# Performance work log

Measured on AMD Instinct MI355X. Metric: run time of the kernel, lower is better.

The kernel has to match this reference:

```python
import math
import jax, jax.numpy as jnp
from jax import lax

D_MODEL = 2048
BATCH = 4
SEQ = 2048
DEPTH = 2
DEC_BATCH = 128
DEC_SEQ = 4

D_MIX = 2 * D_MODEL
W_A = D_MIX // 2
S5_CH = 16
S5_GROUPS = W_A // S5_CH
S5_P = 64
W_S = D_MIX - W_A
SSD_HEADDIM = 64
SSD_HEADS = W_S // SSD_HEADDIM
SSD_GROUPS = 8
SSD_N = 128
CONV_K = 4
CONV_DIM = W_S + 2 * SSD_GROUPS * SSD_N
IN_COLS = 2 * W_A + CONV_DIM + W_S + SSD_HEADS
SSD_CHUNK = 128
EPS = 1e-5
DT_MIN = 1e-3
DT_MAX = 1e-1
LAMBDA_RE_MAX = -1e-4


def rmsnorm(x, w):
    xf = x.astype(jnp.float32)
    y = xf * lax.rsqrt(jnp.mean(xf * xf, axis=-1, keepdims=True) + EPS)
    return (y * w.astype(jnp.float32)).astype(x.dtype)


def s5_branch(u, h0_re, h0_im, lam_re, lam_im, log_step, b_re, b_im, c_re, c_im, d):
    f32 = jnp.float32
    bsz, L, _ = u.shape
    lr = jnp.minimum(lam_re.astype(f32), LAMBDA_RE_MAX)
    li = lam_im.astype(f32)
    step = jnp.exp(log_step.astype(f32))[:, None]
    mag = jnp.exp(lr * step)
    ab_re = mag * jnp.cos(li * step)
    ab_im = mag * jnp.sin(li * step)
    den = lr * lr + li * li
    nr = ab_re - 1.0
    g_re = (nr * lr + ab_im * li) / den
    g_im = (ab_im * lr - nr * li) / den
    br = b_re.astype(f32)
    bi = b_im.astype(f32)
    bb_re = g_re[..., None] * br - g_im[..., None] * bi
    bb_im = g_re[..., None] * bi + g_im[..., None] * br
    uf = u.astype(f32)
    ug = uf.reshape(bsz, L, S5_GROUPS, S5_CH)
    bu_re = jnp.einsum("blgc,gpc->lbgp", ug, bb_re)
    bu_im = jnp.einsum("blgc,gpc->lbgp", ug, bb_im)
    h0r = h0_re.astype(f32)
    h0i = h0_im.astype(f32)
    bu_re = bu_re.at[0].add(ab_re * h0r - ab_im * h0i)
    bu_im = bu_im.at[0].add(ab_re * h0i + ab_im * h0r)
    a_re = jnp.broadcast_to(ab_re, (L, 1, S5_GROUPS, S5_P))
    a_im = jnp.broadcast_to(ab_im, (L, 1, S5_GROUPS, S5_P))

    def combine(e1, e2):
        a1r, a1i, b1r, b1i = e1
        a2r, a2i, b2r, b2i = e2
        return (a2r * a1r - a2i * a1i,
                a2r * a1i + a2i * a1r,
                a2r * b1r - a2i * b1i + b2r,
                a2r * b1i + a2i * b1r + b2i)

    _, _, hr, hi = lax.associative_scan(combine, (a_re, a_im, bu_re, bu_im), axis=0)
    y = (jnp.einsum("lbgp,gcp->blgc", hr, c_re.astype(f32))
         - jnp.einsum("lbgp,gcp->blgc", hi, c_im.astype(f32)))
    y = y.reshape(bsz, L, W_A) + d.astype(f32) * uf
    return y.astype(u.dtype), hr[-1], hi[-1]


def causal_conv(xbc, buf, w, b):
    L = xbc.shape[1]
    xp = jnp.concatenate([buf.astype(xbc.dtype), xbc], axis=1)
    out = b
    for k in range(CONV_K):
        out = out + xp[:, k:k + L] * w[k]
    return jax.nn.silu(out), xp[:, L:]


def segsum(a):
    T = a.shape[-1]
    cs = jnp.cumsum(a, axis=-1)
    diff = cs[..., :, None] - cs[..., None, :]
    mask = jnp.tril(jnp.ones((T, T), dtype=bool))
    return jnp.where(mask, diff, -jnp.inf)


def ssd_scan(x, dt, a, bm, cm, h0):
    f32 = jnp.float32
    bsz, L = x.shape[:2]
    T = math.gcd(L, SSD_CHUNK)
    nc = L // T
    R = SSD_HEADS // SSD_GROUPS
    xd = (x.astype(f32) * dt[..., None]).reshape(bsz, nc, T, SSD_GROUPS, R, SSD_HEADDIM)
    da = (dt * a).reshape(bsz, nc, T, SSD_GROUPS, R).transpose(0, 3, 4, 1, 2)
    bc = bm.astype(f32).reshape(bsz, nc, T, SSD_GROUPS, SSD_N)
    cc = cm.astype(f32).reshape(bsz, nc, T, SSD_GROUPS, SSD_N)
    da_cs = jnp.cumsum(da, axis=-1)
    decay = jnp.exp(segsum(da))
    cb = jnp.einsum("bctgn,bcsgn->bgcts", cc, bc)
    y_diag = jnp.einsum("bgcts,bgrcts,bcsgrp->bctgrp", cb, decay, xd)
    decay_states = jnp.exp(da_cs[..., -1:] - da_cs)
    states = jnp.einsum("bctgn,bgrct,bctgrp->bcgrpn", bc, decay_states, xd)
    h0r = h0.astype(f32).reshape(bsz, 1, SSD_GROUPS, R, SSD_HEADDIM, SSD_N)
    states = jnp.concatenate([h0r, states], axis=1)
    chunk_ends = jnp.pad(da_cs[..., -1], ((0, 0), (0, 0), (0, 0), (1, 0)))
    chunk_decay = jnp.exp(segsum(chunk_ends))
    states = jnp.einsum("bgrzc,bcgrpn->bzgrpn", chunk_decay, states)
    prev_states, final = states[:, :-1], states[:, -1]
    y_off = jnp.einsum("bctgn,bcgrpn,bgrct->bctgrp", cc, prev_states, jnp.exp(da_cs))
    y = (y_diag + y_off).reshape(bsz, L, SSD_HEADS, SSD_HEADDIM)
    return y, final.reshape(bsz, SSD_HEADS, SSD_HEADDIM, SSD_N)


def mixer_layer(x, s5_h_re, s5_h_im, ssd_h, conv_buf,
                norm_w, w_in, lam_re, lam_im, log_step, b_re, b_im, c_re, c_im, s5_d,
                glu_w, glu_b, s5_norm_w, conv_w, conv_b, dt_bias, a_log, ssd_d, ssd_norm_w, w_out):
    bsz, L, _ = x.shape
    f32 = jnp.float32
    h = rmsnorm(x, norm_w)
    proj = h @ w_in
    u_a, z_a, xbc, z_s, dt_raw = jnp.split(
        proj, [W_A, 2 * W_A, 2 * W_A + CONV_DIM, 2 * W_A + CONV_DIM + W_S], axis=-1)

    y_a, s5_re, s5_im = s5_branch(u_a, s5_h_re, s5_h_im, lam_re, lam_im, log_step,
                                  b_re, b_im, c_re, c_im, s5_d)
    g = jax.nn.gelu(y_a)
    y_a = g * jax.nn.sigmoid(g @ glu_w + glu_b)
    y_a = rmsnorm(y_a * jax.nn.silu(z_a), s5_norm_w).astype(x.dtype)

    xbc, conv_new = causal_conv(xbc, conv_buf, conv_w, conv_b)
    xs, bm, cm = jnp.split(xbc, [W_S, W_S + SSD_GROUPS * SSD_N], axis=-1)
    dt = jax.nn.softplus(dt_raw.astype(f32) + dt_bias.astype(f32))
    a = -jnp.exp(a_log.astype(f32))
    xs_h = xs.reshape(bsz, L, SSD_HEADS, SSD_HEADDIM)
    y_s, ssd_new = ssd_scan(xs_h, dt, a,
                            bm.reshape(bsz, L, SSD_GROUPS, SSD_N),
                            cm.reshape(bsz, L, SSD_GROUPS, SSD_N), ssd_h)
    y_s = y_s + ssd_d.astype(f32)[:, None] * xs_h.astype(f32)
    y_s = y_s.reshape(bsz, L, W_S) * jax.nn.silu(z_s.astype(f32))
    y_s = rmsnorm(y_s, ssd_norm_w).astype(x.dtype)

    out = jnp.concatenate([y_a, y_s], axis=-1) @ w_out
    sd = s5_h_re.dtype
    return (x + out, s5_re.astype(sd), s5_im.astype(sd),
            ssd_new.astype(ssd_h.dtype), conv_new.astype(conv_buf.dtype))


def setup_inputs(seed: int = 0) -> dict:
    key = jax.random.key(seed)
    ks = iter(jax.random.split(key, 40))
    f32 = jnp.float32

    def nrm(shape, s):
        return jax.random.normal(next(ks), shape, f32) * s

    x_prompt = nrm((BATCH, SEQ, D_MODEL), 1.0)
    x_sample = nrm((DEC_BATCH, DEC_SEQ, D_MODEL), 1.0)
    state_s5_re = nrm((DEPTH, DEC_BATCH, S5_GROUPS, S5_P), 0.3)
    state_s5_im = nrm((DEPTH, DEC_BATCH, S5_GROUPS, S5_P), 0.3)
    state_ssd = nrm((DEPTH, DEC_BATCH, SSD_HEADS, SSD_HEADDIM, SSD_N), 0.3)
    cache_conv = nrm((DEPTH, DEC_BATCH, CONV_K - 1, CONV_DIM), 1.0)

    norm_w = 1.0 + nrm((DEPTH, D_MODEL), 0.02)
    w_in = nrm((DEPTH, D_MODEL, IN_COLS), D_MODEL ** -0.5)
    n_idx = jnp.arange(S5_P, dtype=f32)
    s5_lambda_re = -0.5 + nrm((DEPTH, S5_GROUPS, S5_P), 0.01)
    s5_lambda_im = math.pi * n_idx + nrm((DEPTH, S5_GROUPS, S5_P), 0.01)
    s5_log_step = jax.random.uniform(next(ks), (DEPTH, S5_GROUPS), f32,
                                     math.log(DT_MIN), math.log(DT_MAX))
    s5_b_re = nrm((DEPTH, S5_GROUPS, S5_P, S5_CH), (2 * S5_CH) ** -0.5)
    s5_b_im = nrm((DEPTH, S5_GROUPS, S5_P, S5_CH), (2 * S5_CH) ** -0.5)
    s5_c_re = nrm((DEPTH, S5_GROUPS, S5_CH, S5_P), S5_P ** -0.5)
    s5_c_im = nrm((DEPTH, S5_GROUPS, S5_CH, S5_P), S5_P ** -0.5)
    s5_d = nrm((DEPTH, W_A), 1.0)
    s5_glu_w = nrm((DEPTH, W_A, W_A), W_A ** -0.5)
    s5_glu_b = nrm((DEPTH, W_A), 0.01)
    s5_norm_w = 1.0 + nrm((DEPTH, W_A), 0.02)
    conv_w = nrm((DEPTH, CONV_K, CONV_DIM), CONV_K ** -0.5)
    conv_b = nrm((DEPTH, CONV_DIM), 0.01)
    dt0 = jnp.exp(jax.random.uniform(next(ks), (DEPTH, SSD_HEADS), f32,
                                     math.log(DT_MIN), math.log(DT_MAX)))
    dt_bias = dt0 + jnp.log(-jnp.expm1(-dt0))
    a_log = jnp.log(jax.random.uniform(next(ks), (DEPTH, SSD_HEADS), f32, 1.0, 16.0))
    ssd_d = 1.0 + nrm((DEPTH, SSD_HEADS), 0.02)
    ssd_norm_w = 1.0 + nrm((DEPTH, W_S), 0.02)
    w_out = nrm((DEPTH, D_MIX, D_MODEL), D_MIX ** -0.5)
    final_norm_w = 1.0 + nrm((D_MODEL,), 0.02)
    return {
        "x_prompt": x_prompt, "x_sample": x_sample,
        "state_s5_re": state_s5_re, "state_s5_im": state_s5_im,
        "state_ssd": state_ssd, "cache_conv": cache_conv,
        "norm_w": norm_w, "w_in": w_in,
        "s5_lambda_re": s5_lambda_re, "s5_lambda_im": s5_lambda_im,
        "s5_log_step": s5_log_step, "s5_b_re": s5_b_re, "s5_b_im": s5_b_im,
        "s5_c_re": s5_c_re, "s5_c_im": s5_c_im, "s5_d": s5_d,
        "s5_glu_w": s5_glu_w, "s5_glu_b": s5_glu_b, "s5_norm_w": s5_norm_w,
        "conv_w": conv_w, "conv_b": conv_b, "dt_bias": dt_bias, "a_log": a_log,
        "ssd_d": ssd_d, "ssd_norm_w": ssd_norm_w, "w_out": w_out,
        "final_norm_w": final_norm_w,
    }


def reference(x_prompt, x_sample, state_s5_re, state_s5_im, state_ssd, cache_conv,
              norm_w, w_in, s5_lambda_re, s5_lambda_im, s5_log_step, s5_b_re, s5_b_im,
              s5_c_re, s5_c_im, s5_d, s5_glu_w, s5_glu_b, s5_norm_w,
              conv_w, conv_b, dt_bias, a_log, ssd_d, ssd_norm_w, w_out, final_norm_w):
    bp = x_prompt.shape[0]
    dtp = x_prompt.dtype
    z_s5 = jnp.zeros((bp, S5_GROUPS, S5_P), dtp)
    z_ssd = jnp.zeros((bp, SSD_HEADS, SSD_HEADDIM, SSD_N), dtp)
    z_conv = jnp.zeros((bp, CONV_K - 1, CONV_DIM), dtp)
    hp, hs = x_prompt, x_sample
    p_re, p_im, p_ssd, p_conv = [], [], [], []
    s_re, s_im, s_ssd, s_conv = [], [], [], []
    for l in range(DEPTH):
        lw = (norm_w[l], w_in[l], s5_lambda_re[l], s5_lambda_im[l], s5_log_step[l],
              s5_b_re[l], s5_b_im[l], s5_c_re[l], s5_c_im[l], s5_d[l],
              s5_glu_w[l], s5_glu_b[l], s5_norm_w[l], conv_w[l], conv_b[l],
              dt_bias[l], a_log[l], ssd_d[l], ssd_norm_w[l], w_out[l])
        hp, a1, a2, a3, a4 = mixer_layer(hp, z_s5, z_s5, z_ssd, z_conv, *lw)
        hs, b1, b2, b3, b4 = mixer_layer(hs, state_s5_re[l], state_s5_im[l],
                                         state_ssd[l], cache_conv[l], *lw)
        p_re.append(a1); p_im.append(a2); p_ssd.append(a3); p_conv.append(a4)
        s_re.append(b1); s_im.append(b2); s_ssd.append(b3); s_conv.append(b4)
    y_prompt = rmsnorm(hp, final_norm_w)
    y_sample = rmsnorm(hs, final_norm_w)
    return (y_prompt, y_sample,
            jnp.stack(p_re), jnp.stack(p_im), jnp.stack(p_ssd), jnp.stack(p_conv),
            jnp.stack(s_re), jnp.stack(s_im), jnp.stack(s_ssd), jnp.stack(s_conv))
```

## Files before the change

kernel.hip:

```cpp
#include <hip/hip_runtime.h>
#include <hip/hip_cooperative_groups.h>
#include <cstdio>
#include <cstdint>
namespace cg = cooperative_groups;

typedef unsigned short bf16_t;
typedef short bf16x8 __attribute__((ext_vector_type(8)));
typedef float f32x4 __attribute__((ext_vector_type(4)));
typedef float f32x2 __attribute__((ext_vector_type(2)));
typedef unsigned u32x4 __attribute__((ext_vector_type(4)));
typedef unsigned u32x2 __attribute__((ext_vector_type(2)));

constexpr int DM = 2048, MP = 8192, MS = 512, MT = MP + MS;
constexpr int SEQ = 2048, NB = 4, DB = 128, DSEQ = 4;
constexpr int INC = 10272, NPROJ = 10240, NPAD = 10368;
constexpr int WA = 2048, NG = 128, NP = 64, NCH = 16;
constexpr int NH = 32, HD = 64, SN = 128, CONVD = 4096;
constexpr float EPS = 1e-5f;

constexpr size_t al256(size_t x) { return (x + 255) & ~(size_t)255; }
constexpr size_t WS_WIN = 0;
constexpr size_t WS_WGLU = WS_WIN + al256((size_t)2 * NPAD * DM * 2);
constexpr size_t WS_WOUT = WS_WGLU + al256((size_t)2 * 2048 * 2048 * 2);
constexpr size_t WS_PROJ = WS_WOUT + al256((size_t)2 * 2048 * 4096 * 2);
// ... 71 lines not shown
    f32x4 v = {0.f, 0.f, 0.f, 0.f};
    if (n < N) { v = *(const f32x4*)(W + (size_t)k * N + n); if (sc0) v *= (k < 2048 ? sc0[k] : sc1[k - 2048]); }
    tl[(n4 + 0) * 65 + kk] = v.x; tl[(n4 + 1) * 65 + kk] = v.y; tl[(n4 + 2) * 65 + kk] = v.z; tl[(n4 + 3) * 65 + kk] = v.w;
  }
  __syncthreads();
  {
    const int n = tid >> 2, kc = (tid & 3) * 16;
    const float* s = tl + n * 65 + kc;
    u32x4 o0, o1;
    o0.x = pk2(s[0], s[1]); o0.y = pk2(s[2], s[3]); o0.z = pk2(s[4], s[5]); o0.w = pk2(s[6], s[7]);
    o1.x = pk2(s[8], s[9]); o1.y = pk2(s[10], s[11]); o1.z = pk2(s[12], s[13]); o1.w = pk2(s[14], s[15]);
    u32x4* dst = (u32x4*)(WT + (size_t)(n0 + n) * K + k0 + kc);
    dst[0] = o0; dst[1] = o1;
  }
  __syncthreads();
}

__device__ __forceinline__ void sincos_own(float ang, float& s, float& c) {
  const float k = rintf(ang * 0.15915494309189535f);
  float r = fmaf(-k, 6.28125f, ang); r = fmaf(-k, 1.9353071795864769e-3f, r);
  const float r2 = r * r;
  float ps = -1.f / 121645100408832000.f;
  ps = fmaf(ps, r2, 1.f / 355687428096000.f);
  ps = fmaf(ps, r2, -1.f / 1307674368000.f);
  ps = fmaf(ps, r2, 1.f / 6227020800.f);
  ps = fmaf(ps, r2, -1.f / 39916800.f);
  ps = fmaf(ps, r2, 1.f / 362880.f);
  ps = fmaf(ps, r2, -1.f / 5040.f);
  ps = fmaf(ps, r2, 1.f / 120.f);
  ps = fmaf(ps, r2, -1.f / 6.f);
  s = fmaf(ps * r2, r, r);
  float pc = 1.f / 2432902008176640000.f;
  pc = fmaf(pc, r2, -1.f / 6402373705728000.f);
  pc = fmaf(pc, r2, 1.f / 20922789888000.f);
  pc = fmaf(pc, r2, -1.f / 87178291200.f);
  pc = fmaf(pc, r2, 1.f / 479001600.f);
  pc = fmaf(pc, r2, -1.f / 3628800.f);
  pc = fmaf(pc, r2, 1.f / 40320.f);
  pc = fmaf(pc, r2, -1.f / 720.f);
  pc = fmaf(pc, r2, 1.f / 24.f);
  pc = fmaf(pc, r2, -0.5f);
  c = fmaf(pc, r2, 1.f);
}

__device__ __forceinline__ void s5_precompute(const Params& P, int l, int g, float* tl) {
  const int tid = opaque_tid();
  float* gre = tl; float* gim = tl + 64;
  if (tid < 64) {
    const int idx = (l * NG + g) * NP + tid;
    const float lr = fminf(P.lam_re[idx], -1e-4f), li = P.lam_im[idx];
    const float step = expf(P.log_step[l * NG + g]);
    const float mag = expf(lr * step);
    float sn, cs; sincos_own(li * step, sn, cs);
    const float abr = mag * cs, abi = mag * sn;
    const float den = lr * lr + li * li, nr = abr - 1.f;
    gre[tid] = (nr * lr + abi * li) / den;
    gim[tid] = (abi * lr - nr * li) / den;
    float* ab = (float*)(P.ws + WS_AB);
    ab[idx] = abr; ab[2 * NG * NP + idx] = abi;
  }
  __syncthreads();
  bf16_t* bbf = (bf16_t*)(P.ws + WS_BBF) + (size_t)(l * NG + g) * 8 * 64 * 8;
  const float* br = P.b_re + (size_t)(l * NG + g) * NP * NCH;
  const float* bi = P.b_im + (size_t)(l * NG + g) * NP * NCH;
  for (int j = 0; j < 16; ++j) {
    const int idx = tid * 16 + j, tile = idx >> 9, lane = (idx >> 3) & 63, e = idx & 7;
    const int pt = tile >> 1, part = tile & 1, p = pt * 16 + (lane & 15), q = lane >> 4, c = q * 8 + e;
    float v = 0.f;
    if (q < 2) { const float a = br[p * NCH + c], b = bi[p * NCH + c]; v = part == 0 ? gre[p] * a - gim[p] * b : gre[p] * b + gim[p] * a; }
    bbf[idx] = (bf16_t)(pk2(v, 0.f) & 0xffff);
  }
  bf16_t* ccf = (bf16_t*)(P.ws + WS_CCF) + (size_t)(l * NG + g) * 4 * 64 * 8;
  const float* cr = P.c_re + (size_t)(l * NG + g) * NCH * NP;
  const float* ci = P.c_im + (size_t)(l * NG + g) * NCH * NP;
  for (int j = 0; j < 8; ++j) {
    const int idx = tid * 8 + j, ks = idx >> 9, lane = (idx >> 3) & 63, e = idx & 7;
    const int c = lane & 15, q = lane >> 4, k = ks * 32 + q * 8 + e, p = k >> 1, part = k & 1;
    const float v = part == 0 ? cr[c * NP + p] : -ci[c * NP + p];
    ccf[idx] = (bf16_t)(pk2(v, 0.f) & 0xffff);
  }
  __syncthreads();
}

__device__ __forceinline__ void phase_prep(const Params& P, unsigned char* lds) {
  float* tl = (float*)(lds + 64);
  const int tid = opaque_tid(), lane = tid & 63, wave = tid >> 6;
  {
    float* ss = (float*)(P.ws + WS_SS);
    for (int i = blockIdx.x * 256 + tid; i < 8 * MT; i += gridDim.x * 256) ss[MT + i] = 0.f;
    if (blockIdx.x == 0 && tid < 64) ((int*)(P.ws + WS_CNT))[tid] = 0;
    if (blockIdx.x == 1) for (int i = tid; i < 2 * 2 * 34 * 16; i += 256) ((int*)(P.ws + WS_FLG))[i] = 0;
  }
  constexpr int T_WIN = 2 * 32 * (NPAD / 64), T_GLU = 2 * 32 * 32, T_OUT = 2 * 64 * 32, T_X = MT / 4, T_S5 = 2 * NG;
  constexpr int T_ALL = T_WIN + T_GLU + T_OUT + T_X + T_S5;
  for (int t = blockIdx.x; t < T_ALL; t += gridDim.x) {
    int r = t;
    if (r < T_WIN) { const int per = 32 * (NPAD / 64), l = r / per; transpose_tile(P.w_in + (size_t)l * DM * INC, DM, INC, (bf16_t*)(P.ws + WS_WIN) + (size_t)l * NPAD * DM, P.norm_w + l * DM, P.norm_w + l * DM, r % per, tl); continue; }
    r -= T_WIN;
    if (r < T_GLU) { const int per = 32 * 32, l = r / per; transpose_tile(P.glu_w + (size_t)l * 2048 * 2048, 2048, 2048, (bf16_t*)(P.ws + WS_WGLU) + (size_t)l * 2048 * 2048, nullptr, nullptr, r % per, tl); continue; }
    r -= T_GLU;
    if (r < T_OUT) { const int per = 64 * 32, l = r / per; transpose_tile(P.w_out + (size_t)l * 4096 * 2048, 4096, 2048, (bf16_t*)(P.ws + WS_WOUT) + (size_t)l * 2048 * 4096, P.s5_norm_w + l * 2048, P.ssd_norm_w + l * 2048, r % per, tl); continue; }
    r -= T_OUT;
    if (r < T_X) {
      const int row = r * 4 + wave;
      const float* src = row < MP ? P.x_prompt + (size_t)row * DM : P.x_sample + (size_t)(row - MP) * DM;
      bf16_t* dst = (bf16_t*)(P.ws + WS_XB) + (size_t)row * DM;
      float s = 0.f;
#pragma unroll
      for (int j = 0; j < 8; ++j) {
        const f32x4 v = *(const f32x4*)(src + (j * 64 + lane) * 4);
        s += v.x * v.x + v.y * v.y + v.z * v.z + v.w * v.w;
        u32x2 o; o.x = pk2(v.x, v.y); o.y = pk2(v.z, v.w);
        *(u32x2*)(dst + (j * 64 + lane) * 4) = o;
      }
      s = wave_sum(s);
      if (lane == 0) ((float*)(P.ws + WS_SS))[row] = s;
      continue;
    }
    r -= T_X;
    s5_precompute(P, r / NG, r % NG, tl);
  }
}

constexpr int G_IN = 0, G_GLU = 1, G_OUT = 2;

__device__ __forceinline__ bool gemm_unit_of(int v, int NT, int& pm, int& pn) {
  const int total = 34 * NT;
  if (v >= total) return false;
  const int ng = NT >> 3, rem = NT & 7;
  if (v < ng * 272) { const int pg = v / 272, w = v % 272; pm = w >> 3; pn = pg * 8 + (w & 7); }
  else { const int w = v - ng * 272; pm = w / rem; pn = ng * 8 + w % rem; }
  return true;
}


struct NextUnit { int kind; int l; int v; };
__device__ __forceinline__ int* panel_flag(const Params& P, int l, int kind, int pm);
__device__ __forceinline__ bool gemm_unit_of(int v, int NT, int& pm, int& pn);
__device__ __forceinline__ void gemm_operands(const Params& P, int mode, int l, const bf16_t*& A, const bf16_t*& Bt, int& ld) {
  if (mode == G_IN) { A = (const bf16_t*)(P.ws + WS_XB); Bt = (const bf16_t*)(P.ws + WS_WIN) + (size_t)l * NPAD * DM; ld = 2048; }
  else if (mode == G_GLU) { A = (const bf16_t*)(P.ws + WS_G); Bt = (const bf16_t*)(P.ws + WS_WGLU) + (size_t)l * 2048 * 2048; ld = 2048; }
  else { A = (const bf16_t*)(P.ws + WS_ACT); Bt = (const bf16_t*)(P.ws + WS_WOUT) + (size_t)l * 2048 * 4096; ld = 4096; }
}
__device__ __forceinline__ void next_decode(const Params& P, const NextUnit& nx, const bf16_t*& A, const bf16_t*& Bt, int& ld, int& pm, int& pn, const int*& flag) {
  if (nx.kind == 1) { gemm_operands(P, G_IN, nx.l, A, Bt, ld); gemm_unit_of(nx.v, 81, pm, pn); flag = nullptr; }
  else {
    const int v = nx.v, l = nx.l;
    if (v < 544) { gemm_unit_of(v, 16, pm, pn); gemm_operands(P, G_GLU, l, A, Bt, ld); flag = nullptr; }
    else if (v < 1088) { gemm_unit_of(v - 544, 16, pm, pn); gemm_operands(P, G_OUT, l, A, Bt, ld); flag = panel_flag(P, l, 0, pm); }
    else { gemm_unit_of(v - 1088, 81, pm, pn); gemm_operands(P, G_IN, l + 1, A, Bt, ld); flag = panel_flag(P, l, 1, pm); }
  }
}

template <int MODE>
__device__ __forceinline__ bool gemm_unit(const Params& P, int l, int pm, int pn, unsigned char* lds, int dummy, bool staged, const NextUnit& nx) {
  constexpr int K = MODE == G_OUT ? 4096 : 2048;
  constexpr int NK = K / 32;
  const bf16_t* A = MODE == G_IN ? (const bf16_t*)(P.ws + WS_XB) : MODE == G_GLU ? (const bf16_t*)(P.ws + WS_G) : (const bf16_t*)(P.ws + WS_ACT);
  const bf16_t* Bt = MODE == G_IN ? (const bf16_t*)(P.ws + WS_WIN) + (size_t)l * NPAD * DM
                   : MODE == G_GLU ? (const bf16_t*)(P.ws + WS_WGLU) + (size_t)l * 2048 * 2048
                                   : (const bf16_t*)(P.ws + WS_WOUT) + (size_t)l * 2048 * 4096;
  const int tid = opaque_tid(), lane = tid & 63, wave = tid >> 6, wr = wave >> 1, wc = wave & 1, fr = lane & 15, fq = lane >> 4;
  unsigned char* base = lds + 64;
  const int grow = tid >> 2, gch = (tid & 3) ^ ((((tid >> 2) >> 3) & 1) << 1);
  const bf16_t* Ag = A + (size_t)(pm * 256 + grow) * K + gch * 8;
  const bf16_t* Bg = Bt + (size_t)(pn * 128 + grow) * K + gch * 8;
  const int swz = (fq ^ ((fr >> 3) << 1)) << 4;
  const int a_rd = (wr * 128 + fr) * 64 + swz;
  const int b_rd = 16384 + (wc * 64 + fr) * 64 + swz;

  f32x4 acc[8][4];
#pragma unroll
  for (int mi = 0; mi < 8; ++mi)
#pragma unroll
    for (int ni = 0; ni < 4; ++ni) acc[mi][ni] = (f32x4){0.f, 0.f, 0.f, 0.f};

  auto stage_tile = [&](int kt, unsigned char* st) __attribute__((always_inline)) {
#pragma unroll
    for (int i = 0; i < 4; ++i) __builtin_amdgcn_global_load_lds((const unsigned*)(Ag + (size_t)i * 64 * K + kt * 32), (unsigned*)(st + (tid + i * 256) * 16), 16, 0, 0);
#pragma unroll
    for (int i = 0; i < 2; ++i) __builtin_amdgcn_global_load_lds((const unsigned*)(Bg + (size_t)i * 64 * K + kt * 32), (unsigned*)(st + 16384 + (tid + i * 256) * 16), 16, 0, 0);
  };
  if (!staged) stage_tile(0, base);
  __syncthreads();
  int* dec = (int*)(lds + 16);

  auto kstep = [&](int kt, bool last) __attribute__((always_inline)) {
    unsigned char* cur = base + (kt & 1) * 24576;
    unsigned char* nxt = base + ((kt & 1) ^ 1) * 24576;
    if (!last) stage_tile(kt + 1, nxt);
    else if (nx.kind && *dec) {
      const bf16_t *nA, *nB; int nld, npm, npn; const int* nflag;
      next_decode(P, nx, nA, nB, nld, npm, npn, nflag);
      const bf16_t* nAg = nA + (size_t)(npm * 256 + grow) * nld + gch * 8;
      const bf16_t* nBg = nB + (size_t)(npn * 128 + grow) * nld + gch * 8;
#pragma unroll
      for (int i = 0; i < 4; ++i) __builtin_amdgcn_global_load_lds((const unsigned*)(nAg + (size_t)i * 64 * nld), (unsigned*)(nxt + (tid + i * 256) * 16), 16, 0, 0);
#pragma unroll
      for (int i = 0; i < 2; ++i) __builtin_amdgcn_global_load_lds((const unsigned*)(nBg + (size_t)i * 64 * nld), (unsigned*)(nxt + 16384 + (tid + i * 256) * 16), 16, 0, 0);
    }
    __builtin_amdgcn_sched_barrier(0);
    if (MODE == G_OUT && kt == NK / 2) {
      const float* ssa = (const float*)(P.ws + WS_SS) + (3 + l) * MT;
      const float* sss = (const float*)(P.ws + WS_SS) + (5 + l) * MT;
#pragma unroll
      for (int mi = 0; mi < 8; ++mi) {
        const int row = pm * 256 + wr * 128 + mi * 16 + fr;
        const float ra = rsqrtf(ssa[row] * (1.f / 2048.f) + EPS), rs = rsqrtf(sss[row] * (1.f / 2048.f) + EPS);
        const float ratio = ra / rs;
#pragma unroll
        for (int ni = 0; ni < 4; ++ni) acc[mi][ni] *= ratio;
      }
    }
    bf16x8 af[8], bfr[4];
#pragma unroll
    for (int ni = 0; ni < 4; ++ni) bfr[ni] = *(const bf16x8*)(cur + b_rd + ni * 1024);
    af[0] = *(const bf16x8*)(cur + a_rd);
    af[1] = *(const bf16x8*)(cur + a_rd + 1024);
    __builtin_amdgcn_sched_barrier(0);
    __builtin_amdgcn_s_setprio(1);
#pragma unroll
    for (int mi = 0; mi < 8; ++mi) {
      if (mi + 2 < 8) af[mi + 2] = *(const bf16x8*)(cur + a_rd + (mi + 2) * 1024);
#pragma unroll
      for (int ni = 0; ni < 4; ++ni) acc[mi][ni] = MFMA16(bfr[ni], af[mi], acc[mi][ni]);
      __builtin_amdgcn_sched_barrier(0);
    }
    __builtin_amdgcn_s_setprio(0);
    __syncthreads();
  };
#pragma unroll 1
  for (int kt = 0; kt < NK - 1; ++kt) {
    if (kt == NK - 2 && tid == 0) {
      int ok = 0;
      if (nx.kind) { const bf16_t *nA, *nB; int nld, npm, npn; const int* nflag; next_decode(P, nx, nA, nB, nld, npm, npn, nflag);
                     ok = nflag == nullptr || __hip_atomic_load(nflag, __ATOMIC_RELAXED, __HIP_MEMORY_SCOPE_AGENT) >= 16; }
      *dec = ok;
    }
    kstep(kt, false);
  }
  kstep(NK - 1, true);

  const int row0 = pm * 256 + wr * 128 + fr, col0 = pn * 128 + wc * 64 + fq * 4;
  if (MODE == G_IN) {
    const float* ssx = (const float*)(P.ws + WS_SS) + l * MT;
    bf16_t* proj = (bf16_t*)(P.ws + WS_PROJ);
    float* dtb = (float*)(P.ws + WS_DT);
#pragma unroll
    for (int mi = 0; mi < 8; ++mi) {
      const int row = row0 + mi * 16;
      const float rs = rsqrtf(ssx[row] * (1.f / 2048.f) + EPS);
#pragma unroll
      for (int ni = 0; ni < 4; ++ni) {
        const f32x4 v = acc[mi][ni] * rs;
        const int col = col0 + ni * 16;
        if (pn < 80) { u32x2 o; o.x = pk2(v.x, v.y); o.y = pk2(v.z, v.w); *(u32x2*)(proj + (size_t)row * NPROJ + col) = o; }
        else if (col < NPROJ + 32) { *(f32x4*)(dtb + (size_t)row * 32 + (col - NPROJ)) = v; }
      }
    }
  } else if (MODE == G_GLU) {
    const bf16_t* gbuf = (const bf16_t*)(P.ws + WS_G);
    const bf16_t* proj = (const bf16_t*)(P.ws + WS_PROJ);
    bf16_t* act = (bf16_t*)(P.ws + WS_ACT);
    float* ssa = (float*)(P.ws + WS_SS) + (dummy ? 7 : 3 + l) * MT;
    const float* gb_ = P.glu_b + l * 2048;
#pragma unroll
    for (int mi = 0; mi < 8; ++mi) {
      const int row = row0 + mi * 16;
      float ss = 0.f;
#pragma unroll
      for (int ni = 0; ni < 4; ++ni) {
        const int col = col0 + ni * 16;
        const f32x4 bv = *(const f32x4*)(gb_ + col);
        const u32x2 gw = *(const u32x2*)(gbuf + (size_t)row * 2048 + col);
        const u32x2 zw = *(const u32x2*)(proj + (size_t)row * NPROJ + 2048 + col);
        const f32x4 a = acc[mi][ni] + bv;
        const float v0 = bflo(gw.x) * sigmoidf_(a.x) * siluf_(bflo(zw.x));
        const float v1 = bfhi(gw.x) * sigmoidf_(a.y) * siluf_(bfhi(zw.x));
        const float v2 = bflo(gw.y) * sigmoidf_(a.z) * siluf_(bflo(zw.y));
        const float v3 = bfhi(gw.y) * sigmoidf_(a.w) * siluf_(bfhi(zw.y));
        ss += v0 * v0 + v1 * v1 + v2 * v2 + v3 * v3;
        u32x2 o; o.x = pk2(v0, v1); o.y = pk2(v2, v3);
        st_wt8(act + (size_t)row * 4096 + col, o);
      }
      ss += __shfl_xor(ss, 16); ss += __shfl_xor(ss, 32);
      if (fq == 0) atomicAdd(ssa + row, ss);
    }
  } else {
    const float* sss = (const float*)(P.ws + WS_SS) + (5 + l) * MT;
    float* ssx = (float*)(P.ws + WS_SS) + (l + 1) * MT;
    float* xres = (float*)(P.ws + WS_XRES);
    bf16_t* xb = (bf16_t*)(P.ws + WS_XB);
#pragma unroll
    for (int mi = 0; mi < 8; ++mi) {
      const int row = row0 + mi * 16;
      const float rs = rsqrtf(sss[row] * (1.f / 2048.f) + EPS);
      const float* xold = l == 0 ? (row < MP ? P.x_prompt + (size_t)row * DM : P.x_sample + (size_t)(row - MP) * DM) : xres + (size_t)row * DM;
      float ss = 0.f;
#pragma unroll
      for (int ni = 0; ni < 4; ++ni) {
        const int col = col0 + ni * 16;
        const f32x4 xo = *(const f32x4*)(xold + col);
        const f32x4 v = xo + acc[mi][ni] * rs;
        ss += v.x * v.x + v.y * v.y + v.z * v.z + v.w * v.w;
        st_wt8(xres + (size_t)row * DM + col, (u32x2){__float_as_uint(v.x), __float_as_uint(v.y)});
        st_wt8(xres + (size_t)row * DM + col + 2, (u32x2){__float_as_uint(v.z), __float_as_uint(v.w)});
        u32x2 o; o.x = pk2(v.x, v.y); o.y = pk2(v.z, v.w);
        st_wt8(xb + (size_t)row * DM + col, o);
      }
      ss += __shfl_xor(ss, 16); ss += __shfl_xor(ss, 32);
      if (fq == 0) atomicAdd(ssx + row, ss);
    }
  }
  return nx.kind && *dec != 0;
}

template <int MODE>
__device__ __forceinline__ void phase_gemm(const Params& P, int l, unsigned char* lds, int dummy = 0) {
  constexpr int NT = MODE == G_IN ? 81 : 16;
  const int slots = gridDim.x >> 3, xcd = blockIdx.x & 7, slot = blockIdx.x >> 3;
  bool staged = false;
  for (int i = 0;; ++i) {
    const int v = (i * 8 + xcd) * slots + slot;
    int pm, pn;
    if (!gemm_unit_of(v, NT, pm, pn)) break;
    NextUnit nx{};
    nx.v = ((i + 1) * 8 + xcd) * slots + slot; nx.l = l; nx.kind = nx.v < 34 * NT ? 1 : 0;
    staged = gemm_unit<MODE>(P, l, pm, pn, lds, dummy, staged, nx);
  }
}


__device__ __forceinline__ int* panel_flag(const Params& P, int l, int kind, int pm) { return (int*)(P.ws + WS_FLG) + ((l * 2 + kind) * 34 + pm) * 16; }
__device__ __forceinline__ void panel_wait(int* flag, int need) {
  if (threadIdx.x == 0) { while (__hip_atomic_load(flag, __ATOMIC_RELAXED, __HIP_MEMORY_SCOPE_AGENT) < need) __builtin_amdgcn_s_sleep(4); }
  __syncthreads();
  asm volatile("" ::: "memory");
}
__device__ __forceinline__ void panel_signal(int* flag) {
  asm volatile("s_waitcnt vmcnt(0)" ::: "memory");
  __syncthreads();
  if (threadIdx.x == 0) __hip_atomic_fetch_add(flag, 1, __ATOMIC_RELAXED, __HIP_MEMORY_SCOPE_AGENT);
}
__device__ __forceinline__ void chain_decode(const Params& P, int l, int v, int nGLU, int nOUT, int total, int& mode, int& pm, int& pn, const int*& flag) {
  if (v < nGLU) { mode = G_GLU; gemm_unit_of(v, 16, pm, pn); flag = nullptr; }
  else if (v < nGLU + nOUT) { mode = G_OUT; gemm_unit_of(v - nGLU, 16, pm, pn); flag = panel_flag(P, l, 0, pm); }
  else { mode = G_IN; gemm_unit_of(v - nGLU - nOUT, 81, pm, pn); flag = panel_flag(P, l, 1, pm); }
}
template <int l>
__device__ __forceinline__ void phase_chain(const Params& P, unsigned char* lds) {
  constexpr int nGLU = 34 * 16, nOUT = 34 * 16, nIN = l == 0 ? 34 * 81 : 0, total = nGLU + nOUT + nIN;
  const int slots = gridDim.x >> 3, xcd = blockIdx.x & 7, slot = blockIdx.x >> 3;
  bool staged = false;
  for (int i = 0;; ++i) {
    const int v = (i * 8 + xcd) * slots + slot;
    if (v >= total) break;
    int mode, pm, pn; const int* flag;
    chain_decode(P, l, v, nGLU, nOUT, total, mode, pm, pn, flag);
    NextUnit nx{};
    nx.v = ((i + 1) * 8 + xcd) * slots + slot; nx.l = l; nx.kind = nx.v < total ? 2 : 0;
    if (mode == G_GLU) {
      staged = gemm_unit<G_GLU>(P, l, pm, pn, lds, 0, staged, nx);
      panel_signal(panel_flag(P, l, 0, pm));
    } else if (mode == G_OUT) {
      if (!staged) panel_wait(panel_flag(P, l, 0, pm), 16);
      staged = gemm_unit<G_OUT>(P, l, pm, pn, lds, 0, staged, nx);
      panel_signal(panel_flag(P, l, 1, pm));
    } else if (l == 0) {
      if (!staged) panel_wait(panel_flag(P, l, 1, pm), 16);
      staged = gemm_unit<G_IN>(P, l + 1, pm, pn, lds, 0, staged, nx);
    }
  }
}

__device__ __forceinline__ void conv8(const u32x4* r, int i, const f32x4* w, const f32x4* bias, float* o) {
#pragma unroll
  for (int hf = 0; hf < 2; ++hf) {
    f32x4 a = bias[hf];
#pragma unroll
    for (int k = 0; k < 4; ++k) {
      const u32x4 rv = r[i + k];
      const unsigned w0 = hf == 0 ? rv.x : rv.z, w1 = hf == 0 ? rv.y : rv.w;
      const f32x4 wk = w[k * 2 + hf];
      a.x = fmaf(wk.x, bflo(w0), a.x); a.y = fmaf(wk.y, bfhi(w0), a.y);
      a.z = fmaf(wk.z, bflo(w1), a.z); a.w = fmaf(wk.w, bfhi(w1), a.w);
    }
    o[hf * 4 + 0] = siluf_(a.x); o[hf * 4 + 1] = siluf_(a.y); o[hf * 4 + 2] = siluf_(a.z); o[hf * 4 + 3] = siluf_(a.w);
  }
}
__device__ __forceinline__ void store8f(float* dst, u32x4 v) {
  *(f32x4*)dst = (f32x4){bflo(v.x), bfhi(v.x), bflo(v.y), bfhi(v.y)};
  *(f32x4*)(dst + 4) = (f32x4){bflo(v.z), bfhi(v.z), bflo(v.w), bfhi(v.w)};
}

__device__ __forceinline__ void phase_conv(const Params& P, int l) {
  const int tid = opaque_tid();
  const int gsz = gridDim.x * 256, gid = blockIdx.x * 256 + tid;
  const bf16_t* proj = (const bf16_t*)(P.ws + WS_PROJ);
  bf16_t* xc = (bf16_t*)(P.ws + WS_XC);
  const float* cw = P.conv_w + (size_t)l * 4 * CONVD;
  const float* cb = P.conv_b + (size_t)l * CONVD;
#pragma unroll 1
  for (int it = gid; it < (MP / 8) * 512; it += gsz) {
    const int ch0 = (it & 511) * 8, row0 = (it >> 9) * 8, t0 = row0 & (SEQ - 1);
    u32x4 r[11];
#pragma unroll
    for (int j = 0; j < 11; ++j) {
      r[j] = (u32x4){0u, 0u, 0u, 0u};
      if (t0 - 3 + j >= 0) r[j] = *(const u32x4*)(proj + (size_t)(row0 - 3 + j) * NPROJ + 4096 + ch0);
    }
    f32x4 w[8], bias[2];
#pragma unroll
    for (int k = 0; k < 4; ++k) { w[k * 2] = *(const f32x4*)(cw + k * CONVD + ch0); w[k * 2 + 1] = *(const f32x4*)(cw + k * CONVD + ch0 + 4); }
    bias[0] = *(const f32x4*)(cb + ch0); bias[1] = *(const f32x4*)(cb + ch0 + 4);
#pragma unroll
    for (int i = 0; i < 8; ++i) {
      float o[8]; conv8(r, i, w, bias, o);
      u32x4 q; q.x = pk2(o[0], o[1]); q.y = pk2(o[2], o[3]); q.z = pk2(o[4], o[5]); q.w = pk2(o[6], o[7]);
      *(u32x4*)(xc + (size_t)(row0 + i) * CONVD + ch0) = q;
    }
    if (t0 == SEQ - 8) {
      const int bb = row0 >> 11;
#pragma unroll
      for (int j = 0; j < 3; ++j) store8f(P.out + O_CONVP + ((size_t)(l * NB + bb) * 3 + j) * CONVD + ch0, r[8 + j]);
    }
  }
#pragma unroll 1
  for (int it = gid; it < DB * 512; it += gsz) {
    const int ch0 = (it & 511) * 8, bb = it >> 9, row0 = MP + bb * 4;
    u32x4 r[7];
#pragma unroll
    for (int j = 0; j < 3; ++j) {
      const float* cp = P.cache_conv + ((size_t)(l * DB + bb) * 3 + j) * CONVD + ch0;
      const f32x4 c0 = *(const f32x4*)cp, c1 = *(const f32x4*)(cp + 4);
      r[j].x = pk2(c0.x, c0.y); r[j].y = pk2(c0.z, c0.w); r[j].z = pk2(c1.x, c1.y); r[j].w = pk2(c1.z, c1.w);
    }
#pragma unroll
    for (int j = 0; j < 4; ++j) r[3 + j] = *(const u32x4*)(proj + (size_t)(row0 + j) * NPROJ + 4096 + ch0);
    f32x4 w[8], bias[2];
#pragma unroll
    for (int k = 0; k < 4; ++k) { w[k * 2] = *(const f32x4*)(cw + k * CONVD + ch0); w[k * 2 + 1] = *(const f32x4*)(cw + k * CONVD + ch0 + 4); }
    bias[0] = *(const f32x4*)(cb + ch0); bias[1] = *(const f32x4*)(cb + ch0 + 4);
#pragma unroll
    for (int i = 0; i < 4; ++i) {
      float o[8]; conv8(r, i, w, bias, o);
      u32x4 q; q.x = pk2(o[0], o[1]); q.y = pk2(o[2], o[3]); q.z = pk2(o[4], o[5]); q.w = pk2(o[6], o[7]);
      *(u32x4*)(xc + (size_t)(row0 + i) * CONVD + ch0) = q;
    }
#pragma unroll
    for (int j = 0; j < 3; ++j) store8f(P.out + O_CONVS + ((size_t)(l * DB + bb) * 3 + j) * CONVD + ch0, r[4 + j]);
  }
  {
    const float* dtb = (const float*)(P.ws + WS_DT);
// ... 329 lines not shown
      *(f32x4*)dst = (f32x4){bflo(v.x), bfhi(v.x), bflo(v.y), bfhi(v.y)};
      *(f32x4*)(dst + 4) = (f32x4){bflo(v.z), bfhi(v.z), bflo(v.w), bfhi(v.w)};
    }
    if (tid >= 192 && tid < 196) dts[tid - 192] = L.dtv;
    float zt[4];
#pragma unroll
    for (int t = 0; t < 4; ++t) zt[t] = L.zt[t];
    __syncthreads();
    if (i + 1 < 8) ssd_sample_load(P, l, task + 1, tid, L);
    f32x4 hs[8];
#pragma unroll
    for (int j = 0; j < 8; ++j) hs[j] = *(const f32x4*)(St + p * 132 + n0 + j * 4);
#pragma unroll
    for (int t = 0; t < 4; ++t) {
      const float dtv = dts[t], dA = __expf(dtv * a_h), xv = xs[t * 64 + p], xdt = xv * dtv;
      float yp = 0.f;
#pragma unroll
      for (int j = 0; j < 8; ++j) {
        const f32x4 bv = *(const f32x4*)(Bs + t * 128 + n0 + j * 4);
        const f32x4 cv = *(const f32x4*)(Cs + t * 128 + n0 + j * 4);
        hs[j] = hs[j] * dA + bv * xdt;
        yp += hs[j].x * cv.x + hs[j].y * cv.y + hs[j].z * cv.z + hs[j].w * cv.w;
      }
      yp += __shfl_xor(yp, 1); yp += __shfl_xor(yp, 2);
      const int row = row0 + t;
      float v = 0.f;
      if (nq == 0) {
        v = (yp + dsk * xv) * siluf_(zt[t]);
        act[(size_t)row * 4096 + 2048 + h * 64 + p] = (bf16_t)(pk2(v, 0.f) & 0xffff);
      }
      const float ss = wave_sum(v * v);
      if (lane == 0) atomicAdd(sss + row, ss);
    }
#pragma unroll
    for (int j = 0; j < 8; ++j) *(f32x4*)(St + p * 132 + n0 + j * 4) = hs[j];
    __syncthreads();
    float* so = P.out + O_SSDS + ((size_t)(l * DB + b) * NH + h) * HD * SN;
#pragma unroll
    for (int j = 0; j < 8; ++j) { const int f = (j * 256 + tid) * 4; *(f32x4*)(so + f) = *(const f32x4*)(St + (f >> 7) * 132 + (f & 127)); }
  }
}

__device__ __forceinline__ void phase_mix(const Params& P, int l, unsigned char* lds, int dummy = 0) {
  int* counter = (int*)(P.ws + WS_CNT) + l + (dummy ? 8 : 0);
  int* slot = (int*)lds;
  constexpr int T0 = 128, T1 = T0 + 512, T2 = T1 + DB * NH / 8, T3 = T2 + NG;
  for (;;) {
    const int t = next_task(counter, slot);
    if (t >= T3) break;
    const int mask = dummy ? (P.probe >> 4) : 15;
    if (t < T0) { if (mask & 1) ssd_prompt_task(P, l, t >> 5, t & 31, lds, dummy); }
    else if (t < T1) { const int q = t - T0; if (mask & 2) s5_block_task<false>(P, l, q & 127, q >> 7, lds); }
    else if (t < T2) { if (mask & 4) ssd_sample_batch(P, l, t - T1, lds, dummy); }
    else { if (mask & 8) s5_block_task<true>(P, l, t - T2, 0, lds); }
  }
}

__device__ __forceinline__ void phase_final(const Params& P) {
  const int tid = opaque_tid(), lane = tid & 63, wave = tid >> 6;
  const float* xres = (const float*)(P.ws + WS_XRES);
  const float* ssx = (const float*)(P.ws + WS_SS) + 2 * MT;
  for (int r4 = blockIdx.x; r4 < MT / 4; r4 += gridDim.x) {
    const int row = r4 * 4 + wave;
    const float rs = rsqrtf(ssx[row] * (1.f / 2048.f) + EPS);
    float* dst = P.out + (size_t)row * DM;
#pragma unroll
    for (int j = 0; j < 8; ++j) {
      const f32x4 v = *(const f32x4*)(xres + (size_t)row * DM + (j * 64 + lane) * 4);
      const f32x4 w = *(const f32x4*)(P.final_w + (j * 64 + lane) * 4);
      *(f32x4*)(dst + (j * 64 + lane) * 4) = v * rs * w;
    }
  }
}

__global__ void __launch_bounds__(256, 2) hymba_fwd(Params P) {
  extern __shared__ __attribute__((aligned(16))) unsigned char lds[];
  cg::grid_group grid = cg::this_grid();
  for (int ph = P.ph_lo; ph < P.ph_hi; ++ph) {
    if (ph > P.ph_lo) grid.sync();
#ifndef TEST_PH
#define TEST_PH -1
#endif
    if (ph == 0) phase_prep(P, lds);
    else if (ph == 1) phase_gemm<G_IN>(P, 0, lds);
    else if (ph == 2 || ph == 5) phase_conv(P, ph == 2 ? 0 : 1);
    else if (ph == 3 || ph == 6) phase_mix(P, ph == 3 ? 0 : 1, lds);
    else if (ph == 4) phase_chain<0>(P, lds);
    else if (ph == 7) phase_chain<1>(P, lds);
    else phase_final(P);
  }
}

extern "C" void kernel_launch(void* const* d_in, const int* in_sizes, int n_in, void* d_out, int out_size, void* d_ws, size_t ws_size, hipStream_t stream) {
  static int grid_blocks = 0;
  if (!grid_blocks) {
    int dev = 0, cus = 0, per_cu = 0;
    hipGetDevice(&dev);
    hipDeviceGetAttribute(&cus, hipDeviceAttributeMultiprocessorCount, dev);
    hipFuncSetAttribute((const void*)hymba_fwd, hipFuncAttributeMaxDynamicSharedMemorySize, LDS_BYTES);
    hipOccupancyMaxActiveBlocksPerMultiprocessor(&per_cu, (const void*)hymba_fwd, 256, LDS_BYTES);
    if (per_cu > 2) per_cu = 2;
    if (per_cu < 1) per_cu = 1;
    grid_blocks = cus * per_cu;
    if (ws_size < WS_END) fprintf(stderr, "workspace too small: %zu < %zu\n", ws_size, (size_t)WS_END);
  }
  Params p{};
  const float** ip = (const float**)&p;
  for (int i = 0; i < 27; ++i) ip[i] = (const float*)d_in[i];
  p.out = (float*)d_out; p.ws = (unsigned char*)d_ws; p.ph_lo = 0; p.ph_hi = 9; p.probe = PROBE_BITS;
  void* args[] = {&p};
  hipError_t e = hipLaunchCooperativeKernel((const void*)hymba_fwd, dim3(grid_blocks), dim3(256), args, LDS_BYTES, stream);
  if (e != hipSuccess) fprintf(stderr, "cooperative launch failed: %s (grid %d)\n", hipGetErrorString(e), grid_blocks);
}
```

Measured before the change: 2.939 ms.

## Defer non-layer-0 weight transposes into GEMM tail; drop cross-unit prefetch

The prep phase now transposes only the layer-0 input-projection weights. The remaining weight transposes (GLU, output, layer-1 input) are moved into the first GEMM phase and run by blocks that sit idle in that phase's final partial wave of tiles. This is meant to take the weight re-layout off the critical path before the first GEMM and fill the tail imbalance. The change also removes the cross-unit next-tile prefetch and its flag probing, and the software-pipelined A-fragment loads inside the k-loop, going back to a simpler loop. That simplification may cost some overlap between consecutive GEMM tiles.

```diff
diff --git a/kernel.hip b/kernel.hip
--- a/kernel.hip
+++ b/kernel.hip
@@ -177,6 +177,24 @@
   __syncthreads();
 }
 
+constexpr int TW_WIN = 2 * 32 * (NPAD / 64), TW_GLU = 2 * 32 * 32, TW_OUT = 2 * 64 * 32, TW_ALL = TW_WIN + TW_GLU + TW_OUT;
+__device__ __forceinline__ void weight_tile_task(const Params& P, int r, float* tl) {
+  if (r < TW_WIN) { const int per = 32 * (NPAD / 64), l = r / per; transpose_tile(P.w_in + (size_t)l * DM * INC, DM, INC, (bf16_t*)(P.ws + WS_WIN) + (size_t)l * NPAD * DM, P.norm_w + l * DM, P.norm_w + l * DM, r % per, tl); return; }
+  r -= TW_WIN;
+  if (r < TW_GLU) { const int per = 32 * 32, l = r / per; transpose_tile(P.glu_w + (size_t)l * 2048 * 2048, 2048, 2048, (bf16_t*)(P.ws + WS_WGLU) + (size_t)l * 2048 * 2048, nullptr, nullptr, r % per, tl); return; }
+  r -= TW_GLU;
+  { const int per = 64 * 32, l = r / per; transpose_tile(P.w_out + (size_t)l * 4096 * 2048, 4096, 2048, (bf16_t*)(P.ws + WS_WOUT) + (size_t)l * 2048 * 4096, P.s5_norm_w + l * 2048, P.ssd_norm_w + l * 2048, r % per, tl); }
+}
+__device__ __forceinline__ void deferred_weights(const Params& P, unsigned char* lds) {
+  float* tl = (float*)(lds + 64);
+  const int grid = gridDim.x, slots = grid >> 3, q = (blockIdx.x & 7) * slots + (blockIdx.x >> 3);
+  const int leftover = (34 * 81) % grid;
+  int rank = q, n = grid;
+  if (leftover != 0) { if (q < leftover) return; rank = q - leftover; n = grid - leftover; }
+  __syncthreads();
+  for (int r = 32 * (NPAD / 64) + rank; r < TW_ALL; r += n) weight_tile_task(P, r, tl);
+}
+
 __device__ __forceinline__ void phase_prep(const Params& P, unsigned char* lds) {
   float* tl = (float*)(lds + 64);
   const int tid = opaque_tid(), lane = tid & 63, wave = tid >> 6;
@@ -186,16 +204,12 @@
     if (blockIdx.x == 0 && tid < 64) ((int*)(P.ws + WS_CNT))[tid] = 0;
     if (blockIdx.x == 1) for (int i = tid; i < 2 * 2 * 34 * 16; i += 256) ((int*)(P.ws + WS_FLG))[i] = 0;
   }
-  constexpr int T_WIN = 2 * 32 * (NPAD / 64), T_GLU = 2 * 32 * 32, T_OUT = 2 * 64 * 32, T_X = MT / 4, T_S5 = 2 * NG;
-  constexpr int T_ALL = T_WIN + T_GLU + T_OUT + T_X + T_S5;
+  constexpr int T_W0 = 32 * (NPAD / 64), T_X = MT / 4, T_S5 = 2 * NG;
+  constexpr int T_ALL = T_W0 + T_X + T_S5;
   for (int t = blockIdx.x; t < T_ALL; t += gridDim.x) {
     int r = t;
-    if (r < T_WIN) { const int per = 32 * (NPAD / 64), l = r / per; transpose_tile(P.w_in + (size_t)l * DM * INC, DM, INC, (bf16_t*)(P.ws + WS_WIN) + (size_t)l * NPAD * DM, P.norm_w + l * DM, P.norm_w + l * DM, r % per, tl); continue; }
-    r -= T_WIN;
-    if (r < T_GLU) { const int per = 32 * 32, l = r / per; transpose_tile(P.glu_w + (size_t)l * 2048 * 2048, 2048, 2048, (bf16_t*)(P.ws + WS_WGLU) + (size_t)l * 2048 * 2048, nullptr, nullptr, r % per, tl); continue; }
-    r -= T_GLU;
-    if (r < T_OUT) { const int per = 64 * 32, l = r / per; transpose_tile(P.w_out + (size_t)l * 4096 * 2048, 4096, 2048, (bf16_t*)(P.ws + WS_WOUT) + (size_t)l * 2048 * 4096, P.s5_norm_w + l * 2048, P.ssd_norm_w + l * 2048, r % per, tl); continue; }
-    r -= T_OUT;
+    if (r < T_W0) { weight_tile_task(P, r, tl); continue; }
+    r -= T_W0;
     if (r < T_X) {
       const int row = r * 4 + wave;
       const float* src = row < MP ? P.x_prompt + (size_t)row * DM : P.x_sample + (size_t)(row - MP) * DM;
@@ -228,27 +242,8 @@
   return true;
 }
 
-
-struct NextUnit { int kind; int l; int v; };
-__device__ __forceinline__ int* panel_flag(const Params& P, int l, int kind, int pm);
-__device__ __forceinline__ bool gemm_unit_of(int v, int NT, int& pm, int& pn);
-__device__ __forceinline__ void gemm_operands(const Params& P, int mode, int l, const bf16_t*& A, const bf16_t*& Bt, int& ld) {
-  if (mode == G_IN) { A = (const bf16_t*)(P.ws + WS_XB); Bt = (const bf16_t*)(P.ws + WS_WIN) + (size_t)l * NPAD * DM; ld = 2048; }
-  else if (mode == G_GLU) { A = (const bf16_t*)(P.ws + WS_G); Bt = (const bf16_t*)(P.ws + WS_WGLU) + (size_t)l * 2048 * 2048; ld = 2048; }
-  else { A = (const bf16_t*)(P.ws + WS_ACT); Bt = (const bf16_t*)(P.ws + WS_WOUT) + (size_t)l * 2048 * 4096; ld = 4096; }
-}
-__device__ __forceinline__ void next_decode(const Params& P, const NextUnit& nx, const bf16_t*& A, const bf16_t*& Bt, int& ld, int& pm, int& pn, const int*& flag) {
-  if (nx.kind == 1) { gemm_operands(P, G_IN, nx.l, A, Bt, ld); gemm_unit_of(nx.v, 81, pm, pn); flag = nullptr; }
-  else {
-    const int v = nx.v, l = nx.l;
-    if (v < 544) { gemm_unit_of(v, 16, pm, pn); gemm_operands(P, G_GLU, l, A, Bt, ld); flag = nullptr; }
-    else if (v < 1088) { gemm_unit_of(v - 544, 16, pm, pn); gemm_operands(P, G_OUT, l, A, Bt, ld); flag = panel_flag(P, l, 0, pm); }
-    else { gemm_unit_of(v - 1088, 81, pm, pn); gemm_operands(P, G_IN, l + 1, A, Bt, ld); flag = panel_flag(P, l, 1, pm); }
-  }
-}
-
 template <int MODE>
-__device__ __forceinline__ bool gemm_unit(const Params& P, int l, int pm, int pn, unsigned char* lds, int dummy, bool staged, const NextUnit& nx) {
+__device__ __forceinline__ void gemm_unit(const Params& P, int l, int pm, int pn, unsigned char* lds, int dummy) {
   constexpr int K = MODE == G_OUT ? 4096 : 2048;
   constexpr int NK = K / 32;
   const bf16_t* A = MODE == G_IN ? (const bf16_t*)(P.ws + WS_XB) : MODE == G_GLU ? (const bf16_t*)(P.ws + WS_G) : (const bf16_t*)(P.ws + WS_ACT);
@@ -276,24 +271,13 @@
 #pragma unroll
     for (int i = 0; i < 2; ++i) __builtin_amdgcn_global_load_lds((const unsigned*)(Bg + (size_t)i * 64 * K + kt * 32), (unsigned*)(st + 16384 + (tid + i * 256) * 16), 16, 0, 0);
   };
-  if (!staged) stage_tile(0, base);
+  stage_tile(0, base);
   __syncthreads();
-  int* dec = (int*)(lds + 16);
-
-  auto kstep = [&](int kt, bool last) __attribute__((always_inline)) {
+
+  for (int kt = 0; kt < NK; ++kt) {
     unsigned char* cur = base + (kt & 1) * 24576;
     unsigned char* nxt = base + ((kt & 1) ^ 1) * 24576;
-    if (!last) stage_tile(kt + 1, nxt);
-    else if (nx.kind && *dec) {
-      const bf16_t *nA, *nB; int nld, npm, npn; const int* nflag;
-      next_decode(P, nx, nA, nB, nld, npm, npn, nflag);
-      const bf16_t* nAg = nA + (size_t)(npm * 256 + grow) * nld + gch * 8;
-      const bf16_t* nBg = nB + (size_t)(npn * 128 + grow) * nld + gch * 8;
-#pragma unroll
-      for (int i = 0; i < 4; ++i) __builtin_amdgcn_global_load_lds((const unsigned*)(nAg + (size_t)i * 64 * nld), (unsigned*)(nxt + (tid + i * 256) * 16), 16, 0, 0);
-#pragma unroll
-      for (int i = 0; i < 2; ++i) __builtin_amdgcn_global_load_lds((const unsigned*)(nBg + (size_t)i * 64 * nld), (unsigned*)(nxt + 16384 + (tid + i * 256) * 16), 16, 0, 0);
-    }
+    if (kt + 1 < NK) stage_tile(kt + 1, nxt);
     __builtin_amdgcn_sched_barrier(0);
     if (MODE == G_OUT && kt == NK / 2) {
       const float* ssa = (const float*)(P.ws + WS_SS) + (3 + l) * MT;
@@ -309,32 +293,17 @@
     }
     bf16x8 af[8], bfr[4];
 #pragma unroll
+    for (int mi = 0; mi < 8; ++mi) af[mi] = *(const bf16x8*)(cur + a_rd + mi * 1024);
+#pragma unroll
     for (int ni = 0; ni < 4; ++ni) bfr[ni] = *(const bf16x8*)(cur + b_rd + ni * 1024);
-    af[0] = *(const bf16x8*)(cur + a_rd);
-    af[1] = *(const bf16x8*)(cur + a_rd + 1024);
-    __builtin_amdgcn_sched_barrier(0);
     __builtin_amdgcn_s_setprio(1);
 #pragma unroll
-    for (int mi = 0; mi < 8; ++mi) {
-      if (mi + 2 < 8) af[mi + 2] = *(const bf16x8*)(cur + a_rd + (mi + 2) * 1024);
+    for (int mi = 0; mi < 8; ++mi)
 #pragma unroll
       for (int ni = 0; ni < 4; ++ni) acc[mi][ni] = MFMA16(bfr[ni], af[mi], acc[mi][ni]);
-      __builtin_amdgcn_sched_barrier(0);
-    }
     __builtin_amdgcn_s_setprio(0);
     __syncthreads();
-  };
-#pragma unroll 1
-  for (int kt = 0; kt < NK - 1; ++kt) {
-    if (kt == NK - 2 && tid == 0) {
-      int ok = 0;
-      if (nx.kind) { const bf16_t *nA, *nB; int nld, npm, npn; const int* nflag; next_decode(P, nx, nA, nB, nld, npm, npn, nflag);
-                     ok = nflag == nullptr || __hip_atomic_load(nflag, __ATOMIC_RELAXED, __HIP_MEMORY_SCOPE_AGENT) >= 16; }
-      *dec = ok;
-    }
-    kstep(kt, false);
-  }
-  kstep(NK - 1, true);
+  }
 
   const int row0 = pm * 256 + wr * 128 + fr, col0 = pn * 128 + wc * 64 + fq * 4;
   if (MODE == G_IN) {
@@ -407,21 +376,17 @@
       if (fq == 0) atomicAdd(ssx + row, ss);
     }
   }
-  return nx.kind && *dec != 0;
 }
 
 template <int MODE>
 __device__ __forceinline__ void phase_gemm(const Params& P, int l, unsigned char* lds, int dummy = 0) {
   constexpr int NT = MODE == G_IN ? 81 : 16;
   const int slots = gridDim.x >> 3, xcd = blockIdx.x & 7, slot = blockIdx.x >> 3;
-  bool staged = false;
   for (int i = 0;; ++i) {
     const int v = (i * 8 + xcd) * slots + slot;
     int pm, pn;
     if (!gemm_unit_of(v, NT, pm, pn)) break;
-    NextUnit nx{};
-    nx.v = ((i + 1) * 8 + xcd) * slots + slot; nx.l = l; nx.kind = nx.v < 34 * NT ? 1 : 0;
-    staged = gemm_unit<MODE>(P, l, pm, pn, lds, dummy, staged, nx);
+    gemm_unit<MODE>(P, l, pm, pn, lds, dummy);
   }
 }
 
@@ -437,33 +402,26 @@
   __syncthreads();
   if (threadIdx.x == 0) __hip_atomic_fetch_add(flag, 1, __ATOMIC_RELAXED, __HIP_MEMORY_SCOPE_AGENT);
 }
-__device__ __forceinline__ void chain_decode(const Params& P, int l, int v, int nGLU, int nOUT, int total, int& mode, int& pm, int& pn, const int*& flag) {
-  if (v < nGLU) { mode = G_GLU; gemm_unit_of(v, 16, pm, pn); flag = nullptr; }
-  else if (v < nGLU + nOUT) { mode = G_OUT; gemm_unit_of(v - nGLU, 16, pm, pn); flag = panel_flag(P, l, 0, pm); }
-  else { mode = G_IN; gemm_unit_of(v - nGLU - nOUT, 81, pm, pn); flag = panel_flag(P, l, 1, pm); }
-}
-template <int l>
-__device__ __forceinline__ void phase_chain(const Params& P, unsigned char* lds) {
-  constexpr int nGLU = 34 * 16, nOUT = 34 * 16, nIN = l == 0 ? 34 * 81 : 0, total = nGLU + nOUT + nIN;
+__device__ __forceinline__ void phase_chain(const Params& P, int l, unsigned char* lds) {
+  const int nGLU = 34 * 16, nOUT = 34 * 16, nIN = l == 0 ? 34 * 81 : 0, total = nGLU + nOUT + nIN;
   const int slots = gridDim.x >> 3, xcd = blockIdx.x & 7, slot = blockIdx.x >> 3;
-  bool staged = false;
   for (int i = 0;; ++i) {
     const int v = (i * 8 + xcd) * slots + slot;
     if (v >= total) break;
-    int mode, pm, pn; const int* flag;
-    chain_decode(P, l, v, nGLU, nOUT, total, mode, pm, pn, flag);
-    NextUnit nx{};
-    nx.v = ((i + 1) * 8 + xcd) * slots + slot; nx.l = l; nx.kind = nx.v < total ? 2 : 0;
-    if (mode == G_GLU) {
-      staged = gemm_unit<G_GLU>(P, l, pm, pn, lds, 0, staged, nx);
+    int pm, pn;
+    if (v < nGLU) {
+      gemm_unit_of(v, 16, pm, pn);
+      gemm_unit<G_GLU>(P, l, pm, pn, lds, 0);
       panel_signal(panel_flag(P, l, 0, pm));
-    } else if (mode == G_OUT) {
-      if (!staged) panel_wait(panel_flag(P, l, 0, pm), 16);
-      staged = gemm_unit<G_OUT>(P, l, pm, pn, lds, 0, staged, nx);
+    } else if (v < nGLU + nOUT) {
+      gemm_unit_of(v - nGLU, 16, pm, pn);
+      panel_wait(panel_flag(P, l, 0, pm), 16);
+      gemm_unit<G_OUT>(P, l, pm, pn, lds, 0);
       panel_signal(panel_flag(P, l, 1, pm));
-    } else if (l == 0) {
-      if (!staged) panel_wait(panel_flag(P, l, 1, pm), 16);
-      staged = gemm_unit<G_IN>(P, l + 1, pm, pn, lds, 0, staged, nx);
+    } else {
+      gemm_unit_of(v - nGLU - nOUT, 81, pm, pn);
+      panel_wait(panel_flag(P, l, 1, pm), 16);
+      gemm_unit<G_IN>(P, l + 1, pm, pn, lds, 0);
     }
   }
 }
@@ -959,11 +917,10 @@
 #define TEST_PH -1
 #endif
     if (ph == 0) phase_prep(P, lds);
-    else if (ph == 1) phase_gemm<G_IN>(P, 0, lds);
+    else if (ph == 1) { phase_gemm<G_IN>(P, 0, lds); deferred_weights(P, lds); }
     else if (ph == 2 || ph == 5) phase_conv(P, ph == 2 ? 0 : 1);
     else if (ph == 3 || ph == 6) phase_mix(P, ph == 3 ? 0 : 1, lds);
-    else if (ph == 4) phase_chain<0>(P, lds);
-    else if (ph == 7) phase_chain<1>(P, lds);
+    else if (ph == 4 || ph == 7) phase_chain(P, ph == 4 ? 0 : 1, lds);
     else phase_final(P);
   }
 }
```

After: 2.886 ms. About the same (-1.8%).
